# Optimization experiments

Measured on AMD Instinct MI355X. Metric: run time of the kernel, lower is better.

The kernel has to match this reference:

```python
"""One inference step of a 4-layer hybrid decoder trunk (RWKV-7 time mixing || chunked causal gMLP spatial gating).

Each layer: h -> RMSNorm -> ONE combined input projection whose columns are partitioned into
  RWKV-7 branch : r, k, v (D_R each), decay low-rank down (R_W), in-context-rate low-rank down (R_A)
                  [these columns pass through a learned width-2 token shift], SiLU gate (D_R)
  SGU branch    : u, v (D_G each), SiLU gate (D_G)
  merge gates   : gate_a, gate_b (D_MODEL each)
RWKV-7 branch: wkv7 per-token recurrence S_t = S_{t-1}(diag(w_t) - kk_t (kk_t*a_t)^T) + v_t k_t^T, y_t = S_t r_t,
  per-head group norm + bonus term, times SiLU gate, projected to D_MODEL.
SGU branch: u * (W_s LN(v) + b) with W_s a lower-triangular 128x128 position-mixing matrix per channel group
  applied inside 128-aligned chunks, times SiLU gate, projected to D_MODEL.
Merge: sigmoid(gate_a)*A + sigmoid(gate_b)*B, then one output projection, residual add. Final RMSNorm.

Inputs:
  x_prompt    (BATCH, SEQ, D_MODEL)      new sequences, positions 0..SEQ-1
  x_sample    (DEC_BATCH, DEC_SEQ, D_MODEL) new tokens at positions PAST_LEN..PAST_LEN+DEC_SEQ-1
  state_wkv   (DEPTH, DEC_BATCH, H_R, HEAD, HEAD)  RWKV-7 matrix state (value x key) per layer
  state_shift (DEPTH, DEC_BATCH, 1, D_SHIFT)       last pre-shift row of the token-shifted projection columns
  + weights (stacked over DEPTH).
Output tuple:
  y_prompt          (BATCH, SEQ, D_MODEL)
  y_sample          (DEC_BATCH, DEC_SEQ, D_MODEL)
  new_wkv_prompt    (DEPTH, BATCH, H_R, HEAD, HEAD)
  new_shift_prompt  (DEPTH, BATCH, 1, D_SHIFT)
  new_wkv_sample    (DEPTH, DEC_BATCH, H_R, HEAD, HEAD)
  new_shift_sample  (DEPTH, DEC_BATCH, 1, D_SHIFT)
  new_chunk_v_sample(DEPTH, DEC_BATCH, DEC_SEQ, D_G)  normalised SGU v rows of the new chunk
"""
import jax, jax.numpy as jnp
from jax import lax

D_MODEL = 2048
BATCH = 4
SEQ = 2048
DEPTH = 4
DEC_BATCH = 128
DEC_SEQ = 8

HEAD = 64
D_R = D_MODEL // 2
H_R = D_R // HEAD
R_W = 64
R_A = 64
D_SHIFT = 3 * D_R + R_W + R_A
CHUNK = 128
D_G = D_MODEL // 2
N_GROUPS = 8
GW = D_G // N_GROUPS
N_IN = D_SHIFT + D_R + 3 * D_G + 2 * D_MODEL
RMS_EPS = 1e-6
LN_EPS = 1e-5
GN_EPS = 64e-5


def rms_norm(x, g):
    xf = x.astype(jnp.float32)
    y = xf * lax.rsqrt(jnp.mean(xf * xf, axis=-1, keepdims=True) + RMS_EPS)
    return (y * g).astype(x.dtype)


def layer_norm(x, g, b):
    xf = x.astype(jnp.float32)
    mu = jnp.mean(xf, axis=-1, keepdims=True)
    var = jnp.mean(jnp.square(xf - mu), axis=-1, keepdims=True)
    return ((xf - mu) * lax.rsqrt(var + LN_EPS) * g + b).astype(x.dtype)


def wkv7_scan(S0, r, w, k, v, a, b):
    """Per-token RWKV-7 recurrence. r,w,k,v,a,b: (B,T,H,HEAD) f32; S0: (B,H,HEAD_v,HEAD_k)."""
    def step(S, inp):
        r_t, w_t, k_t, v_t, a_t, b_t = inp
        Sa = jnp.einsum('bhvk,bhk->bhv', S, a_t)
        S = S * w_t[:, :, None, :] + Sa[..., None] * b_t[:, :, None, :] + v_t[..., None] * k_t[:, :, None, :]
        y = jnp.einsum('bhvk,bhk->bhv', S, r_t)
        return S, y
    xs = tuple(jnp.swapaxes(t, 0, 1) for t in (r, w, k, v, a, b))
    S, ys = lax.scan(step, S0, xs)
    return S, jnp.swapaxes(ys, 0, 1)


def chunk_spatial_mix(vn, sgu_w, sgu_b):
    """Causal chunked position mixing. vn: (B,T,D_G); chunks of CHUNK start at multiples of CHUNK.
    T is either a multiple of CHUNK (prompt) or < CHUNK (first rows of a new chunk, sample)."""
    Bn, T, _ = vn.shape
    L = CHUNK if T % CHUNK == 0 else T
    C = T // L
    vr = vn.reshape(Bn, C, L, N_GROUPS, GW)
    mask = jnp.tril(jnp.ones((L, L), vn.dtype))
    Wm = sgu_w[:, :L, :L] * mask
    s = jnp.einsum('gts,bcsgd->bctgd', Wm, vr) + jnp.transpose(sgu_b[:, :L])[None, None, :, :, None]
    return s.reshape(Bn, T, D_G)


def mixer_layer(h, shift_prev, S0, norm_g, w_in, shift_mu, w0, w2, a0, a2, k_k, k_a, r_k,
                lnx_g, lnx_b, sgu_ln_g, sgu_ln_b, sgu_w, sgu_b, w_proj_a, w_proj_b, w_out):
    Bn, T, _ = h.shape
    xn = rms_norm(h, norm_g)
    z = xn @ w_in
    zs = z[..., :D_SHIFT]
    zs_prev = jnp.concatenate([shift_prev.astype(z.dtype), zs[:, :-1]], axis=1)
    zs_mix = zs + (zs_prev - zs) * shift_mu
    new_shift = zs[:, -1:]
    r, k, v, wd, ad = jnp.split(zs_mix, [D_R, 2 * D_R, 3 * D_R, 3 * D_R + R_W], axis=-1)
    g_r, u, vg, g_g, gate_a, gate_b = jnp.split(
        z[..., D_SHIFT:], [D_R, D_R + D_G, D_R + 2 * D_G, D_R + 3 * D_G, D_R + 3 * D_G + D_MODEL], axis=-1)

    f32 = jnp.float32
    r, k, v, wd, ad = (t.astype(f32) for t in (r, k, v, wd, ad))
    w_log = -jax.nn.softplus(-(w0 + jnp.tanh(wd) @ w2)) - 0.5
    decay = jnp.exp(-jnp.exp(w_log))
    a_gate = jax.nn.sigmoid(a0 + ad @ a2)
    kk = (k * k_k).reshape(Bn, T, H_R, HEAD)
    kk = kk / jnp.maximum(jnp.linalg.norm(kk, axis=-1, keepdims=True), 1e-12)
    k = k * (1.0 + (a_gate - 1.0) * k_a)
    hs = lambda t: t.reshape(Bn, T, H_R, HEAD)
    rh, kh, vh, ah = hs(r), hs(k), hs(v), hs(a_gate)
    S, y = wkv7_scan(S0.astype(f32), rh, hs(decay), kh, vh, -kk, kk * ah)
    mu = jnp.mean(y, axis=-1, keepdims=True)
    var = jnp.mean(jnp.square(y - mu), axis=-1, keepdims=True)
    y = (y - mu) * lax.rsqrt(var + GN_EPS) * lnx_g.reshape(H_R, HEAD) + lnx_b.reshape(H_R, HEAD)
    y = y + jnp.sum(rh * kh * r_k, axis=-1, keepdims=True) * vh
    y = y.reshape(Bn, T, D_R).astype(h.dtype)
    ya = (y * jax.nn.silu(g_r)) @ w_proj_a

    vn = layer_norm(vg, sgu_ln_g, sgu_ln_b)
    s = chunk_spatial_mix(vn, sgu_w, sgu_b)
    yb = (u * s * jax.nn.silu(g_g)) @ w_proj_b

    m = jax.nn.sigmoid(gate_a) * ya + jax.nn.sigmoid(gate_b) * yb
    return h + m @ w_out, new_shift, S, vn


def setup_inputs(seed: int = 0) -> dict:
    key = jax.random.key(seed)
    ks = jax.random.split(key, 32)
    nrm = lambda k, shape, s: jax.random.normal(k, shape, jnp.float32) * s
    return {
        "x_prompt": nrm(ks[0], (BATCH, SEQ, D_MODEL), 1.0),
        "x_sample": nrm(ks[1], (DEC_BATCH, DEC_SEQ, D_MODEL), 1.0),
        "state_wkv": nrm(ks[2], (DEPTH, DEC_BATCH, H_R, HEAD, HEAD), 0.3),
        "state_shift": nrm(ks[3], (DEPTH, DEC_BATCH, 1, D_SHIFT), 1.0),
        "norm_g": 1.0 + nrm(ks[4], (DEPTH, D_MODEL), 0.05),
        "w_in": nrm(ks[5], (DEPTH, D_MODEL, N_IN), D_MODEL ** -0.5),
        "shift_mu": jax.random.uniform(ks[6], (DEPTH, D_SHIFT), jnp.float32, 0.1, 0.9),
        "w0": nrm(ks[7], (DEPTH, D_R), 0.5),
        "w2": nrm(ks[8], (DEPTH, R_W, D_R), 0.5 * R_W ** -0.5),
        "a0": nrm(ks[9], (DEPTH, D_R), 0.1),
        "a2": nrm(ks[10], (DEPTH, R_A, D_R), R_A ** -0.5),
        "k_k": 0.85 + nrm(ks[11], (DEPTH, D_R), 0.05),
        "k_a": 1.0 + nrm(ks[12], (DEPTH, D_R), 0.05),
        "r_k": nrm(ks[13], (DEPTH, H_R, HEAD), 0.1),
        "lnx_g": 1.0 + nrm(ks[14], (DEPTH, D_R), 0.05),
        "lnx_b": nrm(ks[15], (DEPTH, D_R), 0.02),
        "sgu_ln_g": 1.0 + nrm(ks[16], (DEPTH, D_G), 0.05),
        "sgu_ln_b": nrm(ks[17], (DEPTH, D_G), 0.02),
        "sgu_w": nrm(ks[18], (DEPTH, N_GROUPS, CHUNK, CHUNK), CHUNK ** -0.5),
        "sgu_b": 1.0 + nrm(ks[19], (DEPTH, N_GROUPS, CHUNK), 0.1),
        "w_proj_a": nrm(ks[20], (DEPTH, D_R, D_MODEL), D_R ** -0.5),
        "w_proj_b": nrm(ks[21], (DEPTH, D_G, D_MODEL), D_G ** -0.5),
        "w_out": nrm(ks[22], (DEPTH, D_MODEL, D_MODEL), D_MODEL ** -0.5),
        "final_norm_g": 1.0 + nrm(ks[23], (D_MODEL,), 0.05),
    }


def reference(x_prompt, x_sample, state_wkv, state_shift, norm_g, w_in, shift_mu, w0, w2, a0, a2,
              k_k, k_a, r_k, lnx_g, lnx_b, sgu_ln_g, sgu_ln_b, sgu_w, sgu_b, w_proj_a, w_proj_b,
              w_out, final_norm_g):
    hp, hs = x_prompt, x_sample
    wkv_p, shift_p, wkv_s, shift_s, chunk_v_s = [], [], [], [], []
    shift0 = jnp.zeros((BATCH, 1, D_SHIFT), x_prompt.dtype)
    S0 = jnp.zeros((BATCH, H_R, HEAD, HEAD), jnp.float32)
    for l in range(DEPTH):
        lp = (norm_g[l], w_in[l], shift_mu[l], w0[l], w2[l], a0[l], a2[l], k_k[l], k_a[l], r_k[l],
              lnx_g[l], lnx_b[l], sgu_ln_g[l], sgu_ln_b[l], sgu_w[l], sgu_b[l],
              w_proj_a[l], w_proj_b[l], w_out[l])
        hp, sh_p, S_p, _ = mixer_layer(hp, shift0, S0, *lp)
        hs, sh_s, S_s, vn_s = mixer_layer(hs, state_shift[l], state_wkv[l], *lp)
        wkv_p.append(S_p)
        shift_p.append(sh_p)
        wkv_s.append(S_s.astype(state_wkv.dtype))
        shift_s.append(sh_s.astype(state_shift.dtype))
        chunk_v_s.append(vn_s)
    y_prompt = rms_norm(hp, final_norm_g)
    y_sample = rms_norm(hs, final_norm_g)
    return (y_prompt, y_sample, jnp.stack(wkv_p), jnp.stack(shift_p), jnp.stack(wkv_s),
            jnp.stack(shift_s), jnp.stack(chunk_v_s))
```

## Files before the change

kernel.hip:

```cpp
#include <hip/hip_runtime.h>
#include <hip/hip_cooperative_groups.h>
#include <cstdio>
namespace cg = cooperative_groups;

#ifndef MK_SINGLE
#define MK_SINGLE 1
#endif

#define LAS __attribute__((address_space(3)))
typedef unsigned short bf16_t;
typedef short bf16x8 __attribute__((ext_vector_type(8)));
typedef float f32x4 __attribute__((ext_vector_type(4)));
typedef float f32x2 __attribute__((ext_vector_type(2)));
typedef unsigned u32x4 __attribute__((ext_vector_type(4)));
typedef unsigned u32x2 __attribute__((ext_vector_type(2)));

constexpr int DM = 2048, DEPTH = 4;
constexpr int MP = 8192, MS = 1024, MT = 9216;
constexpr int DSH = 3200;
constexpr int NP = 11520;
constexpr int NIN = 11392;
constexpr int C_R = 0, C_K = 1024, C_V = 2048, C_WD = 3072, C_AD = 3136, C_GR = 3200, C_U = 4224, C_VG = 5248, C_GG = 6272, C_GA = 7296, C_GB = 9344;
constexpr size_t O_YP = 0, O_WKVP = 18874368, O_SHP = 19922944, O_WKVS = 19974144, O_SHS = 53528576, O_CV = 55166976;
constexpr int NPHASE = 1 + 7 * DEPTH;

constexpr int XCD_BAR_WORDS_C = 3456 + 256;
struct Params { const float* in[24]; float* out; char* ws; };
constexpr size_t al256(size_t x) { return (x + 255) & ~(size_t)255; }
constexpr size_t WS_WINT = 0;
constexpr size_t WS_PABT = WS_WINT + al256((size_t)DEPTH * NP * DM * 2);
constexpr size_t WS_WOT = WS_PABT + al256((size_t)DEPTH * DM * DM * 2);
constexpr size_t WS_XN = WS_WOT + al256((size_t)DEPTH * DM * DM * 2);
constexpr size_t WS_Z = WS_XN + al256((size_t)MT * DM * 2);
constexpr size_t WS_VNT = WS_Z + al256((size_t)MT * NP * 2);
constexpr size_t WS_VNTS = WS_VNT + al256((size_t)64 * 1024 * 128 * 2);
constexpr size_t WS_YAB = WS_VNTS + al256((size_t)128 * 1024 * 8 * 2);
constexpr size_t WS_M = WS_YAB + al256((size_t)MT * DM * 2);
constexpr size_t WS_H = WS_M + al256((size_t)MT * DM * 2);
constexpr size_t WS_REC = WS_H + al256((size_t)MT * DM * 4);
constexpr int RECF = 256;
constexpr size_t WS_YBUF = WS_REC + al256((size_t)MT * 16 * RECF * 4);
constexpr size_t WS_PART = WS_YBUF + al256((size_t)MT * 1024 * 4);
constexpr size_t WS_W2T = WS_PART + al256((size_t)2 * MS * DM * 4);
constexpr size_t WS_A2T = WS_W2T + al256((size_t)DEPTH * 1024 * 64 * 2);
constexpr size_t WS_BAR = WS_A2T + al256((size_t)DEPTH * 1024 * 64 * 2);
constexpr size_t WS_END = WS_BAR + al256((size_t)XCD_BAR_WORDS_C * 4);
#define P_X_PROMPT (p.in[0])
#define P_X_SAMPLE (p.in[1])
#define P_STATE_WKV (p.in[2])
#define P_STATE_SHIFT (p.in[3])
#define P_NORM_G (p.in[4])
#define P_W_IN (p.in[5])
#define P_SHIFT_MU (p.in[6])
#define P_W0 (p.in[7])
#define P_W2 (p.in[8])
#define P_A0 (p.in[9])
#define P_A2 (p.in[10])
#define P_K_K (p.in[11])
#define P_K_A (p.in[12])
#define P_R_K (p.in[13])
#define P_LNX_G (p.in[14])
#define P_LNX_B (p.in[15])
#define P_SGU_LN_G (p.in[16])
#define P_SGU_LN_B (p.in[17])
#define P_SGU_W (p.in[18])
#define P_SGU_B (p.in[19])
#define P_W_PROJ_A (p.in[20])
#define P_W_PROJ_B (p.in[21])
#define P_W_OUT (p.in[22])
#define P_FINAL_G (p.in[23])
#define P_WINT ((bf16_t*)(p.ws + WS_WINT))
#define P_PABT ((bf16_t*)(p.ws + WS_PABT))
#define P_WOT ((bf16_t*)(p.ws + WS_WOT))
#define P_XN ((bf16_t*)(p.ws + WS_XN))
#define P_Z ((bf16_t*)(p.ws + WS_Z))
#define P_VNT ((bf16_t*)(p.ws + WS_VNT))
#define P_VNTS ((bf16_t*)(p.ws + WS_VNTS))
#define P_YAB ((bf16_t*)(p.ws + WS_YAB))
#define P_M ((bf16_t*)(p.ws + WS_M))
#define P_H ((float*)(p.ws + WS_H))
#define P_REC ((float*)(p.ws + WS_REC))
#define P_YBUF ((float*)(p.ws + WS_YBUF))
#define P_PART ((float*)(p.ws + WS_PART))
#define P_W2T ((bf16_t*)(p.ws + WS_W2T))
#define P_A2T ((bf16_t*)(p.ws + WS_A2T))

extern __shared__ __attribute__((aligned(16))) unsigned char smem_raw[];

__device__ __forceinline__ int otid() { int t = threadIdx.x; asm volatile("" : "+v"(t)); return t; }
__device__ __forceinline__ float bf2f(bf16_t v) { return __uint_as_float(((unsigned)v) << 16); }
__device__ __forceinline__ float bflo(unsigned v) { return __uint_as_float(v << 16); }
__device__ __forceinline__ float bfhi(unsigned v) { return __uint_as_float(v & 0xffff0000u); }
__device__ __forceinline__ unsigned pk_bf16(float lo, float hi) { unsigned r; asm("v_cvt_pk_bf16_f32 %0, %1, %2" : "=v"(r) : "v"(lo), "v"(hi)); return r; }
template <int CTRL> __device__ __forceinline__ float dppf(float x) { return __int_as_float(__builtin_amdgcn_update_dpp(0, __float_as_int(x), CTRL, 0xF, 0xF, true)); }
__device__ __forceinline__ float red16(float x) { x += dppf<0xB1>(x); x += dppf<0x4E>(x); x += dppf<0x141>(x); x += dppf<0x140>(x); return x; }
__device__ __forceinline__ void red16x2(float& x, float& y) { x += dppf<0xB1>(x); y += dppf<0xB1>(y); x += dppf<0x4E>(x); y += dppf<0x4E>(y); x += dppf<0x141>(x); y += dppf<0x141>(y); x += dppf<0x140>(x); y += dppf<0x140>(y); }
__device__ __forceinline__ float red32(float x) { x = red16(x); x += __shfl_xor(x, 16); return x; }
__device__ __forceinline__ float red64(float x) { x = red16(x); x += __shfl_xor(x, 16); x += __shfl_xor(x, 32); return x; }
__device__ __forceinline__ float sigmoidf_(float x) { return __builtin_amdgcn_rcpf(1.f + __expf(-x)); }
__device__ __forceinline__ float tanhf_(float x) { const float e = __expf(2.f * fminf(fmaxf(x, -15.f), 15.f)); return 1.f - 2.f * __builtin_amdgcn_rcpf(1.f + e); }
__device__ __forceinline__ float siluf_(float x) { return x * __builtin_amdgcn_rcpf(1.f + __expf(-x)); }

namespace pg8 {
constexpr int TAILK = 2;
constexpr int BM = 256, BK = 64, HALF = 128, HTB = HALF * BK * 2, STAGE_BYTES = 8 * HTB, NXCD = 8, WGM = 8;
__device__ __forceinline__ int lds_byte(int r, int c) { const int st = (r >> 4) * 2 + (c >> 5), rr = r & 15, cc = c & 31, ob = rr * 64 + cc * 2; return st * 1024 + (ob ^ (((ob >> 9) & 1) << 5)); }
__device__ __forceinline__ void stage_rc(int b, int& R, int& C) { const int st = b / 1024, sb = b % 1024, swz = sb ^ (((sb >> 9) & 1) << 5); R = (st >> 1) * 16 + swz / 64; C = (st & 1) * 32 + (swz % 64) / 2; }
__device__ __forceinline__ int perm32(int rho) { const int n = rho >> 4, i = rho & 15; return 8 * (i >> 2) + 4 * n + (i & 3); }
struct Unit { int pm, pn, seg, nt, kofs; };
struct Gemm { const bf16_t* A; const bf16_t* Bt; int M, N, K; };
struct StaticOrder {
    int nM, nN, nwg, G, c;
    __device__ void init(int M, int N, int K, int G_, int c_, int split_ = 0, int tail_pm0_ = 0) { nM = M / BM; nN = N / BM; nwg = nM * nN; G = G_; c = c_; split = split_; ntk = K / BK; tail_pm0 = tail_pm0_; }
    int split, ntk;
    int tail_pm0;
    __device__ bool next(int i, Unit& u) const {
        if (tail_pm0 > 0) {
            const int nmain = tail_pm0 * nN; const long L = (long)i * G + c;
            if (L >= nmain) { const long sidx = L - nmain; if (sidx >= (long)(nM - tail_pm0) * nN * TAILK) return false;
                const int tt = (int)(sidx / TAILK), sl = (int)(sidx % TAILK); u.pm = tail_pm0 + tt / nN; u.pn = tt % nN; u.seg = 1 + sl; u.nt = ntk / TAILK; u.kofs = sl * (ntk / TAILK); return true; }
            int wgid = (int)L; { const int q = nmain / NXCD, r = nmain % NXCD, xcd = wgid % NXCD, off = wgid / NXCD; wgid = (xcd < r ? xcd * (q + 1) : r * (q + 1) + (xcd - r) * q) + off; }
            const int nig = WGM * nN, gid = wgid / nig, fm = gid * WGM, gsz = (tail_pm0 - fm) < WGM ? (tail_pm0 - fm) : WGM;
            u.pm = fm + ((wgid % nig) % gsz); u.pn = (wgid % nig) / gsz; u.seg = 0; u.nt = ntk; u.kofs = 0; return true;
        }
        u.seg = split ? (i & 1) : 0; if (split) i >>= 1;
        u.nt = split ? ntk / 2 : ntk; u.kofs = u.seg * u.nt;
        const long L = (long)i * G + c; if (L >= nwg) return false;
        int wgid = (int)L; { const int q = nwg / NXCD, r = nwg % NXCD, xcd = wgid % NXCD, off = wgid / NXCD; wgid = (xcd < r ? xcd * (q + 1) : r * (q + 1) + (xcd - r) * q) + off; }
        const int nig = WGM * nN, gid = wgid / nig, fm = gid * WGM, gsz = (nM - fm) < WGM ? (nM - fm) : WGM;
        u.pm = fm + ((wgid % nig) % gsz); u.pn = (wgid % nig) / gsz; return true;
    }
};

template <class Epi, class Sched>
__device__ __forceinline__ void gemm_phase(LAS unsigned char* lds, const Gemm g, const Sched& S, const Epi& E) {
    const int tid = otid(), wid = __builtin_amdgcn_readfirstlane(tid >> 6), lane = tid & 63, wr = wid >> 2, wc = wid & 3, fr = lane & 15, fq = lane >> 4;
    const int ld = g.K;
    unsigned voffA[2], voffB[2];
#pragma unroll
    for (int i = 0; i < 2; ++i) { int R, C; stage_rc(tid * 16 + i * 8192, R, C); const int Rb = Epi::PERM ? ((R & ~31) + perm32(R & 31)) : R;
        voffA[i] = (unsigned)(R * ld + C) * 2u; voffB[i] = (unsigned)(Rb * ld + C) * 2u; }
    const size_t kstep = (size_t)(BK * 2);
    const size_t hstep = (size_t)HALF * ld * 2;
    const size_t tstep = 2 * hstep;
    const unsigned ldsw = (unsigned)wid * 1024u;
    const int aoff = lds_byte(wr * 64 + fr, fq * 8), boff = lds_byte(wc * 32 + fr, fq * 8);
#define PG8_SA(b, h) (((b) * 2 + (h)) * HTB)
#define PG8_SB(b, h) ((4 + (b) * 2 + (h)) * HTB)
#define PG8_STAGE(bufoff, gbase, voff) do { _Pragma("unroll") for (int _i = 0; _i < 2; ++_i) \
        __builtin_amdgcn_global_load_lds((const unsigned*)((const char*)(gbase) + (voff)[_i]), (LAS unsigned*)(lds + (bufoff) + ldsw + _i * 8192), 16, 0, 0); } while (0)
#define PG8_LDA(dst, b, h) do { _Pragma("unroll") for (int m = 0; m < 4; ++m) _Pragma("unroll") for (int k = 0; k < 2; ++k) dst[m][k] = *(const LAS bf16x8*)(lds + PG8_SA(b, h) + aoff + m * 2048 + k * 1024); } while (0)
#define PG8_LDB(dst, b, h) do { _Pragma("unroll") for (int n = 0; n < 2; ++n) _Pragma("unroll") for (int k = 0; k < 2; ++k) dst[n][k] = *(const LAS bf16x8*)(lds + PG8_SB(b, h) + boff + n * 2048 + k * 1024); } while (0)
#define PG8_MMA(ai, bj, At, Bt) do { __builtin_amdgcn_s_setprio(1); _Pragma("unroll") for (int m = 0; m < 4; ++m) _Pragma("unroll") for (int n = 0; n < 2; ++n) _Pragma("unroll") for (int k = 0; k < 2; ++k) \
        acc[ai][bj][m][n] = __builtin_amdgcn_mfma_f32_16x16x32_bf16(Bt[n][k], At[m][k], acc[ai][bj][m][n], 0, 0, 0); __builtin_amdgcn_s_setprio(0); } while (0)
#define PG8_WAIT_V(n) asm volatile("s_waitcnt vmcnt(" #n ")" ::: "memory")
#define PG8_WAIT_L(n) asm volatile("s_waitcnt lgkmcnt(" #n ")" ::: "memory")
#define PG8_BAR __builtin_amdgcn_s_barrier()
#define PG8_SCHED __builtin_amdgcn_sched_barrier(0)
    Unit cur, nxt; int ui = 0;
    if (!S.next(0, cur)) return;
    f32x4 acc[2][2][4][2];
#pragma unroll
    for (int a = 0; a < 2; ++a)
#pragma unroll
        for (int b = 0; b < 2; ++b)
#pragma unroll
            for (int m = 0; m < 4; ++m)
#pragma unroll
                for (int n = 0; n < 2; ++n) acc[a][b][m][n] = (f32x4){0.f, 0.f, 0.f, 0.f};
    bf16x8 At[4][2], B0[2][2], B1[2][2];
    const char* cA = (const char*)g.A + (size_t)cur.pm * tstep + (size_t)cur.kofs * kstep; const char* cB = (const char*)g.Bt + (size_t)cur.pn * tstep + (size_t)cur.kofs * kstep;
    PG8_STAGE(PG8_SB(0, 0), cB, voffB); PG8_STAGE(PG8_SA(0, 0), cA, voffA); PG8_STAGE(PG8_SB(0, 1), cB + hstep, voffB); PG8_STAGE(PG8_SA(0, 1), cA + hstep, voffA);
    if (wr == 1) PG8_BAR;
    PG8_WAIT_V(4); PG8_BAR;
    PG8_STAGE(PG8_SB(1, 0), cB + kstep, voffB); PG8_STAGE(PG8_SA(1, 0), cA + kstep, voffA); PG8_STAGE(PG8_SB(1, 1), cB + hstep + kstep, voffB);
    PG8_WAIT_V(6); PG8_BAR;
    for (;;) {
        const bool has_next = S.next(ui + 1, nxt);
        const char* nA = has_next ? (const char*)g.A + (size_t)nxt.pm * tstep + (size_t)nxt.kofs * kstep : cA; const char* nB = has_next ? (const char*)g.Bt + (size_t)nxt.pn * tstep + (size_t)nxt.kofs * kstep : cB;
        const int nt = cur.nt;
        for (int t = 0; t < nt; t += 2) {
            const bool last = (t == nt - 2);
            const char* a1 = cA + (size_t)(t + 1) * kstep;
            const char* a2 = last ? nA : cA + (size_t)(t + 2) * kstep; const char* b2 = last ? nB : cB + (size_t)(t + 2) * kstep;
            const char* a3 = a2 + kstep; const char* b3 = b2 + kstep;
            PG8_LDB(B0, 0, 0); PG8_SCHED; PG8_LDA(At, 0, 0); PG8_STAGE(PG8_SA(1, 1), a1 + hstep, voffA);
            PG8_WAIT_L(8); PG8_BAR; PG8_WAIT_L(0); PG8_MMA(0, 0, At, B0); PG8_BAR; PG8_SCHED;
            PG8_LDB(B1, 0, 1); PG8_STAGE(PG8_SB(0, 0), b2, voffB);
            PG8_BAR; PG8_WAIT_L(0); PG8_MMA(0, 1, At, B1); PG8_BAR;
            PG8_LDA(At, 0, 1); PG8_STAGE(PG8_SA(0, 0), a2, voffA);
            PG8_BAR; PG8_WAIT_L(0); PG8_MMA(1, 0, At, B0); PG8_BAR; PG8_SCHED;
            PG8_STAGE(PG8_SB(0, 1), b2 + hstep, voffB);
            PG8_WAIT_V(6); PG8_BAR; PG8_MMA(1, 1, At, B1); PG8_BAR;
            PG8_LDB(B0, 1, 0); PG8_SCHED; PG8_LDA(At, 1, 0); PG8_STAGE(PG8_SA(0, 1), a2 + hstep, voffA);
            PG8_WAIT_L(8); PG8_BAR; PG8_WAIT_L(0); PG8_MMA(0, 0, At, B0); PG8_BAR; PG8_SCHED;
            PG8_LDB(B1, 1, 1); PG8_STAGE(PG8_SB(1, 0), b3, voffB);
            PG8_BAR; PG8_WAIT_L(0); PG8_MMA(0, 1, At, B1); PG8_BAR;
            PG8_LDA(At, 1, 1); PG8_STAGE(PG8_SA(1, 0), a3, voffA);
            PG8_BAR; PG8_WAIT_L(0); PG8_MMA(1, 0, At, B0); PG8_BAR; PG8_SCHED;
            PG8_STAGE(PG8_SB(1, 1), b3 + hstep, voffB);
            PG8_WAIT_V(6); PG8_BAR; PG8_MMA(1, 1, At, B1); PG8_BAR;
        }
        E(acc, cur, wr, wc, fr, fq);
        if (!has_next) break;
        if (!(Epi::SPLIT2 && cur.seg == 0))
#pragma unroll
        for (int a = 0; a < 2; ++a)
#pragma unroll
            for (int b = 0; b < 2; ++b)
#pragma unroll
                for (int m = 0; m < 4; ++m)
#pragma unroll
                    for (int n = 0; n < 2; ++n) acc[a][b][m][n] = (f32x4){0.f, 0.f, 0.f, 0.f};
        cur = nxt; cA = nA; cB = nB; ++ui;
    }
    PG8_WAIT_V(0);
    if (wr == 0) PG8_BAR;
    PG8_BAR;
#undef PG8_SA
#undef PG8_SB
#undef PG8_STAGE
#undef PG8_LDA
#undef PG8_LDB
#undef PG8_MMA
#undef PG8_WAIT_V
#undef PG8_WAIT_L
#undef PG8_BAR
#undef PG8_SCHED
}
}

struct EpiZ {
    static constexpr bool PERM = true, SPLIT2 = false;
    bf16_t* Z;
    __device__ __forceinline__ void operator()(f32x4 (&acc)[2][2][4][2], const pg8::Unit& u, int wr, int wc, int fr, int fq) const {
        const int row0 = u.pm * 256 + wr * 64 + fr, col0 = u.pn * 256 + wc * 32 + 8 * fq;
#pragma unroll
        for (int ai = 0; ai < 2; ++ai)
#pragma unroll
            for (int m = 0; m < 4; ++m) { bf16_t* rowp = Z + (size_t)(row0 + ai * 128 + m * 16) * NP + col0;
#pragma unroll
                for (int bj = 0; bj < 2; ++bj) { const f32x4 v0 = acc[ai][bj][m][0], v1 = acc[ai][bj][m][1];
                    u32x4 o; o[0] = pk_bf16(v0[0], v0[1]); o[1] = pk_bf16(v0[2], v0[3]); o[2] = pk_bf16(v1[0], v1[1]); o[3] = pk_bf16(v1[2], v1[3]);
                    *(u32x4*)(rowp + bj * 128) = o; } }
    }
};
struct EpiMerge {
    static constexpr bool PERM = true, SPLIT2 = true;
    const bf16_t* Z; bf16_t* Mo;
    __device__ __forceinline__ void mid(f32x4 (&acc)[2][2][4][2], const pg8::Unit& u, int wr, int wc, int fr, int fq) const {
        const int row0 = u.pm * 256 + wr * 64 + fr, col0 = u.pn * 256 + wc * 32 + 8 * fq;
#pragma unroll
        for (int ai = 0; ai < 2; ++ai)
#pragma unroll
            for (int m = 0; m < 4; ++m) { const bf16_t* zr = Z + (size_t)(row0 + ai * 128 + m * 16) * NP + col0;
#pragma unroll
                for (int bj = 0; bj < 2; ++bj) { const u32x4 ga = *(const u32x4*)(zr + C_GA + bj * 128), gb = *(const u32x4*)(zr + C_GB + bj * 128);
#pragma unroll
                    for (int q = 0; q < 4; ++q) { const float a0 = bflo(ga[q]), a1 = bfhi(ga[q]), b0 = bflo(gb[q]), b1 = bfhi(gb[q]);
                        const float r0 = (1.f + __expf(-b0)) * __builtin_amdgcn_rcpf(1.f + __expf(-a0)), r1 = (1.f + __expf(-b1)) * __builtin_amdgcn_rcpf(1.f + __expf(-a1));
                        acc[ai][bj][m][q >> 1][(q & 1) * 2] *= r0; acc[ai][bj][m][q >> 1][(q & 1) * 2 + 1] *= r1; } } }
    }
    __device__ __forceinline__ void fin(f32x4 (&acc)[2][2][4][2], const pg8::Unit& u, int wr, int wc, int fr, int fq) const {
        const int row0 = u.pm * 256 + wr * 64 + fr, col0 = u.pn * 256 + wc * 32 + 8 * fq;
#pragma unroll
        for (int ai = 0; ai < 2; ++ai)
#pragma unroll
            for (int m = 0; m < 4; ++m) { const size_t r = (size_t)(row0 + ai * 128 + m * 16); const bf16_t* zr = Z + r * NP + col0; bf16_t* mo = Mo + r * DM + col0;
#pragma unroll
                for (int bj = 0; bj < 2; ++bj) { const u32x4 gb = *(const u32x4*)(zr + C_GB + bj * 128); u32x4 o;
#pragma unroll
                    for (int q = 0; q < 4; ++q) { const float s0 = sigmoidf_(bflo(gb[q])), s1 = sigmoidf_(bfhi(gb[q]));
                        o[q] = pk_bf16(acc[ai][bj][m][q >> 1][(q & 1) * 2] * s0, acc[ai][bj][m][q >> 1][(q & 1) * 2 + 1] * s1); }
                    *(u32x4*)(mo + bj * 128) = o; } }
    }
    __device__ __forceinline__ void operator()(f32x4 (&acc)[2][2][4][2], const pg8::Unit& u, int wr, int wc, int fr, int fq) const {
        if (u.seg == 0) mid(acc, u, wr, wc, fr, fq); else fin(acc, u, wr, wc, fr, fq);
    }
};
struct EpiOut {
    static constexpr bool PERM = false, SPLIT2 = false;
    const float* hp; const float* hs; float* Ho; float* Part;
    __device__ __forceinline__ void operator()(f32x4 (&acc)[2][2][4][2], const pg8::Unit& u, int wr, int wc, int fr, int fq) const {
        const int row0 = u.pm * 256 + wr * 64 + fr, col0 = u.pn * 256 + wc * 32 + 4 * fq;
        if (u.seg) {
            float* pb = Part + ((size_t)(u.seg - 1) * MS + (row0 - MP)) * DM + col0;
#pragma unroll
            for (int ai = 0; ai < 2; ++ai)
#pragma unroll
                for (int m = 0; m < 4; ++m)
#pragma unroll
                    for (int bj = 0; bj < 2; ++bj)
#pragma unroll
                        for (int n = 0; n < 2; ++n) *(f32x4*)(pb + (size_t)(ai * 128 + m * 16) * DM + bj * 128 + n * 16) = acc[ai][bj][m][n];
            return;
        }
        const float* src = (u.pm < 32) ? hp + (size_t)row0 * DM : hs + (size_t)(row0 - MP) * DM;
#pragma unroll
        for (int ai = 0; ai < 2; ++ai)
#pragma unroll
            for (int m = 0; m < 4; ++m) { const size_t ro = (size_t)(ai * 128 + m * 16) * DM + col0; float* dst = Ho + (size_t)row0 * DM + ro;
#pragma unroll
                for (int bj = 0; bj < 2; ++bj)
#pragma unroll
                    for (int n = 0; n < 2; ++n) { const f32x4 o = *(const f32x4*)(src + ro + bj * 128 + n * 16) + acc[ai][bj][m][n]; *(f32x4*)(dst + bj * 128 + n * 16) = o; } }
    }
};

__device__ __forceinline__ void conv_unit(const float* __restrict__ W, int K, int N, int Npad, bf16_t* __restrict__ Wt, int ldt, int unit, int lane) {
    const int nnb = Npad >> 6; const int kb = unit / nnb, nb = unit - kb * nnb;
    const int n = nb * 64 + lane, k0 = kb * 64;
    bf16_t* dst = Wt + (size_t)n * ldt + k0;
    if (n < N) {
        const float* src = W + (size_t)k0 * N + n;
        float v[64];
#pragma unroll
        for (int j = 0; j < 64; ++j) v[j] = src[(size_t)j * N];
#pragma unroll
        for (int kk = 0; kk < 64; kk += 8) { u32x4 o; o[0] = pk_bf16(v[kk], v[kk + 1]); o[1] = pk_bf16(v[kk + 2], v[kk + 3]); o[2] = pk_bf16(v[kk + 4], v[kk + 5]); o[3] = pk_bf16(v[kk + 6], v[kk + 7]);
            *(u32x4*)(dst + kk) = o; }
    } else {
#pragma unroll
        for (int kk = 0; kk < 64; kk += 8) *(u32x4*)(dst + kk) = (u32x4){0u, 0u, 0u, 0u};
    }
}
__device__ void phase_convert(const Params& p, int l, int gw, int nw) {
    const int lane = otid() & 63;
    constexpr int U_IN = (NP / 64) * 32, U_P = 32 * 16, U_O = 32 * 32, U_L = U_IN + 2 * U_P + U_O;
    for (int u = gw; u < U_L; u += nw) {
        int r = u;
        if (r < U_IN) conv_unit(P_W_IN + (size_t)l * DM * NIN, DM, NIN, NP, P_WINT + (size_t)l * NP * DM, DM, r, lane);
        else if ((r -= U_IN) < U_P) conv_unit(P_W_PROJ_A + (size_t)l * 1024 * DM, 1024, DM, DM, P_PABT + (size_t)l * DM * DM, DM, r, lane);
        else if ((r -= U_P) < U_P) conv_unit(P_W_PROJ_B + (size_t)l * 1024 * DM, 1024, DM, DM, P_PABT + (size_t)l * DM * DM + 1024, DM, r, lane);
        else { r -= U_P; conv_unit(P_W_OUT + (size_t)l * DM * DM, DM, DM, DM, P_WOT + (size_t)l * DM * DM, DM, r, lane); }
    }
}

__device__ void phase_rmsnorm(const float* hp, const float* hs, const float* g, bf16_t* obf, float* of32, const float* part, float* hs_w) {
    const int lane = otid() & 63, gw = blockIdx.x * 8 + (otid() >> 6), nw = gridDim.x * 8;
    for (int row = gw; row < MT; row += nw) {
        const f32x4* x = (const f32x4*)(row < MP ? hp + (size_t)row * DM : hs + (size_t)(row - MP) * DM);
        f32x4 v[8]; float ss = 0.f;
#pragma unroll
        for (int i = 0; i < 8; ++i) v[i] = x[lane + 64 * i];
        if (part && row >= MP) {
#pragma unroll
            for (int sl = 0; sl < pg8::TAILK; ++sl) { const f32x4* pp = (const f32x4*)(part + ((size_t)sl * MS + (row - MP)) * DM);
#pragma unroll
                for (int i = 0; i < 8; ++i) v[i] += pp[lane + 64 * i]; }
#pragma unroll
            for (int i = 0; i < 8; ++i) ((f32x4*)(hs_w + (size_t)(row - MP) * DM))[lane + 64 * i] = v[i];
        }
#pragma unroll
        for (int i = 0; i < 8; ++i) ss += v[i][0] * v[i][0] + v[i][1] * v[i][1] + v[i][2] * v[i][2] + v[i][3] * v[i][3];
        ss = red64(ss);
        const float rstd = rsqrtf(ss * (1.f / DM) + 1e-6f);
#pragma unroll
// ... 317 lines not shown
        const f32x4 lg = *(const f32x4*)(P_LNX_G + (size_t)l * 1024 + ch), lb = *(const f32x4*)(P_LNX_B + (size_t)l * 1024 + ch);
        const u32x2 gr = *(const u32x2*)(P_Z + (size_t)row * NP + C_GR + ch);
        const f32x4 yo = d * rs * lg + lb + srk * v4;
        u32x2 o; o[0] = pk_bf16(yo[0] * siluf_(bflo(gr[0])), yo[1] * siluf_(bfhi(gr[0]))); o[1] = pk_bf16(yo[2] * siluf_(bflo(gr[1])), yo[3] * siluf_(bfhi(gr[1])));
        *(u32x2*)(P_YAB + (size_t)row * DM + ch) = o;
    }
}


#define XB_TMO      128
#define XB_XCNT(j)  (256  + 64 * (j))
#define XB_XSUB(j)  (1280 + 64 * (j))
#define XB_XGEN(j)  (2304 + 64 * (j))
#define XB_TOP      3328
#define XB_TOPGEN   3392
#define XCD_BAR_WORDS 3456
#define XB_SPIN_CAP (1u << 20)
__device__ __forceinline__ unsigned xb_ld(unsigned* p)              { return __hip_atomic_load(p, __ATOMIC_RELAXED, __HIP_MEMORY_SCOPE_AGENT); }
__device__ __forceinline__ unsigned xb_add(unsigned* p, unsigned v) { return __hip_atomic_fetch_add(p, v, __ATOMIC_RELAXED, __HIP_MEMORY_SCOPE_AGENT); }
__device__ __forceinline__ unsigned xb_xcc_id() { return (unsigned)__builtin_amdgcn_s_getreg((3 << 11) | 20) & 0xFu; }
#define XB_SPIN(cond, bar) do { unsigned _sp = 0; while (cond) { __builtin_amdgcn_s_sleep(1); \
    if ((++_sp & 255u) == 0u) { if (xb_ld(&(bar)[XB_TMO])) break; if (_sp > XB_SPIN_CAP) { atomicAdd(&(bar)[XB_TMO], 1u); break; } } } } while (0)
struct XcdBarrier { unsigned* bar; unsigned x; volatile LAS unsigned* st; };
__device__ __forceinline__ XcdBarrier xcd_barrier_post(unsigned* bar, volatile LAS unsigned* st) {
    XcdBarrier b; b.bar = bar; b.x = xb_xcc_id(); b.st = st;
    if (threadIdx.x == 0) (void)xb_add(&bar[XB_XCNT(b.x)], 1u);
    return b;
}
__device__ __forceinline__ void xcd_barrier_complete(unsigned* bar, unsigned x, unsigned& nloc, unsigned& nx) {
    const unsigned G = gridDim.x * gridDim.y * gridDim.z;
    unsigned sum, cnt, mine, sp = 0u;
    for (;;) {
        sum = 0u; cnt = 0u; mine = 0u;
#pragma unroll
        for (unsigned j = 0; j < 16; ++j) { const unsigned c = xb_ld(&bar[XB_XCNT(j)]); sum += c; cnt += (c > 0u) ? 1u : 0u; mine = (j == x) ? c : mine; }
        if (sum == G) break;
        __builtin_amdgcn_s_sleep(1);
        if ((++sp & 255u) == 0u) { if (xb_ld(&bar[XB_TMO])) break; if (sp > XB_SPIN_CAP) { atomicAdd(&bar[XB_TMO], 1u); break; } }
    }
    nloc = mine > 0u ? mine : 1u; nx = cnt > 0u ? cnt : 1u;
}
__device__ __forceinline__ void xcd_barrier(const XcdBarrier& b) {
    asm volatile("s_waitcnt vmcnt(0)" ::: "memory");
    __syncthreads();
    if (threadIdx.x == 0) {
        unsigned* bar = b.bar;
        __builtin_amdgcn_s_waitcnt(0);
        unsigned nloc = b.st[0], nx = b.st[1];
        if (nloc == 0u) { xcd_barrier_complete(bar, b.x, nloc, nx); b.st[0] = nloc; b.st[1] = nx; }
        const unsigned old = xb_add(&bar[XB_XSUB(b.x)], 1u);
        const unsigned gen = old / nloc;
        if (old + 1u == (gen + 1u) * nloc) {
            __builtin_amdgcn_fence(__ATOMIC_RELEASE, "agent");
            asm volatile("s_waitcnt vmcnt(0)" ::: "memory");
            const unsigned og = xb_add(&bar[XB_TOP], 1u);
            const unsigned tg = og / nx;
            if (og + 1u == (tg + 1u) * nx) xb_add(&bar[XB_TOPGEN], 1u);
            else XB_SPIN(xb_ld(&bar[XB_TOPGEN]) == tg, bar);
            __builtin_amdgcn_fence(__ATOMIC_ACQUIRE, "agent");
            xb_add(&bar[XB_XGEN(b.x)], 1u);
            asm volatile("s_waitcnt vmcnt(0)" ::: "memory");
        } else {
            XB_SPIN(xb_ld(&bar[XB_XGEN(b.x)]) == gen, bar);
            __builtin_amdgcn_fence(__ATOMIC_ACQUIRE, "agent");
            asm volatile("s_waitcnt vmcnt(0)" ::: "memory");
        }
    }
    __syncthreads();
}

template <int ST> __device__ __forceinline__ void run_stage(const Params& p, int l) {
    LAS unsigned char* lds = (LAS unsigned char*)smem_raw;
    pg8::StaticOrder S;
    if (ST == 7) { { const int gw = blockIdx.x * 8 + (otid() >> 6), lane = otid() & 63;
                     if (gw < 128) { const int l2 = gw >> 5, m2 = (gw >> 4) & 1, u2 = gw & 15;
                         conv_unit((m2 ? P_A2 : P_W2) + (size_t)l2 * 64 * 1024, 64, 1024, 1024, (m2 ? P_A2T : P_W2T) + (size_t)l2 * 1024 * 64, 64, u2, lane); } }
                   { const f32x4* xs = (const f32x4*)P_X_SAMPLE; f32x4* hd = (f32x4*)(P_H + (size_t)MP * DM);
                     for (int i = blockIdx.x * 512 + otid(); i < MS * DM / 4; i += gridDim.x * 512) hd[i] = xs[i]; }
                   phase_convert(p, 0, blockIdx.x * 8 + (otid() >> 6), gridDim.x * 8); phase_rmsnorm(P_X_PROMPT, P_X_SAMPLE, P_NORM_G, P_XN, nullptr, nullptr, nullptr); }
    if (ST == 0) { pg8::Gemm g{P_XN, P_WINT + (size_t)l * NP * DM, MT, NP, DM}; S.init(MT, NP, DM, gridDim.x, blockIdx.x); EpiZ e{P_Z}; pg8::gemm_phase(lds, g, S, e); }
    if (ST == 1) phase_prep(p, l);
    if (ST == 2) phase_scan(p, l);
    if (ST == 3) phase_post(p, l);
    if (ST == 4) { pg8::Gemm g{P_YAB, P_PABT + (size_t)l * DM * DM, MT, DM, DM}; S.init(MT, DM, DM, gridDim.x, blockIdx.x, 1); EpiMerge e{P_Z, P_M}; pg8::gemm_phase(lds, g, S, e); }
    if (ST == 5) { pg8::Gemm g{P_M, P_WOT + (size_t)l * DM * DM, MT, DM, DM}; S.init(MT, DM, DM, gridDim.x, blockIdx.x, 0, MP / 256);
                   EpiOut e{l == 0 ? P_X_PROMPT : P_H, P_H + (size_t)MP * DM, P_H, P_PART}; pg8::gemm_phase(lds, g, S, e); }
    if (ST == 6) { if (l < DEPTH - 1) phase_rmsnorm(P_H, P_H + (size_t)MP * DM, P_NORM_G + (size_t)(l + 1) * DM, P_XN, nullptr, P_PART, P_H + (size_t)MP * DM);
                   else phase_rmsnorm(P_H, P_H + (size_t)MP * DM, P_FINAL_G, nullptr, p.out + O_YP, P_PART, P_H + (size_t)MP * DM); }
}

#if MK_SINGLE
#ifndef REP0
#define REP0 1
#endif
#ifndef REP1
#define REP1 1
#endif
#ifndef REP2
#define REP2 1
#endif
#ifndef REP3
#define REP3 1
#endif
#ifndef REP4
#define REP4 1
#endif
#ifndef REP6
#define REP6 1
#endif
#ifndef REP7
#define REP7 1
#endif
__global__ void __launch_bounds__(512, 2) mega(Params p) {
    cg::grid_group grid = cg::this_grid();
    __shared__ uint4 xb_words;
    if (threadIdx.x == 0) xb_words = make_uint4(0u, 0u, 0u, 0u);
    __syncthreads();
    const XcdBarrier xb = xcd_barrier_post((unsigned*)(p.ws + WS_BAR), (volatile LAS unsigned*)&xb_words);
#define GSYNC() xcd_barrier(xb)
    for (int r = 0; r < REP7; ++r) { run_stage<7>(p, 0); grid.sync(); }
    for (int l = 0; l < DEPTH; ++l) {
        for (int r = 0; r < REP0; ++r) { run_stage<0>(p, l); GSYNC(); }
        for (int r = 0; r < REP1; ++r) { run_stage<1>(p, l); GSYNC(); }
        for (int r = 0; r < REP2; ++r) { run_stage<2>(p, l); GSYNC(); }
        for (int r = 0; r < REP3; ++r) { run_stage<3>(p, l); GSYNC(); }
        for (int r = 0; r < REP4; ++r) { run_stage<4>(p, l); GSYNC(); }
        run_stage<5>(p, l); GSYNC();
        for (int r = 0; r < REP6; ++r) { run_stage<6>(p, l); if (l + 1 < DEPTH || r + 1 < REP6) GSYNC(); }
    }
}
#else
template <int ST> __global__ void __launch_bounds__(512, 2) stage_k(Params p, int l) { run_stage<ST>(p, l); }
#endif

template <class K> static void set_lds(K k, size_t bytes) { (void)hipFuncSetAttribute((const void*)k, hipFuncAttributeMaxDynamicSharedMemorySize, (int)bytes); }

extern "C" void kernel_launch(void* const* d_in, const int* in_sizes, int n_in, void* d_out, int out_size, void* d_ws, size_t ws_size, hipStream_t stream) {
    constexpr size_t kDynLds = 131072;
    static int grid_blocks = 0;
    if (!grid_blocks) {
        int dev = 0, cus = 0;
        (void)hipGetDevice(&dev);
        (void)hipDeviceGetAttribute(&cus, hipDeviceAttributeMultiprocessorCount, dev);
#if MK_SINGLE
        int per_cu = 0;
        set_lds(mega, kDynLds);
        (void)hipOccupancyMaxActiveBlocksPerMultiprocessor(&per_cu, mega, 512, kDynLds);
        if (per_cu < 1) fprintf(stderr, "occupancy query returned %d\n", per_cu);
#else
        set_lds(stage_k<0>, kDynLds); set_lds(stage_k<1>, kDynLds); set_lds(stage_k<2>, kDynLds); set_lds(stage_k<3>, kDynLds);
        set_lds(stage_k<4>, kDynLds); set_lds(stage_k<5>, kDynLds); set_lds(stage_k<6>, kDynLds); set_lds(stage_k<7>, kDynLds);
#endif
        grid_blocks = cus > 0 ? cus : 256;
    }
    Params p{};
    for (int i = 0; i < 24; ++i) p.in[i] = (const float*)d_in[i];
    p.out = (float*)d_out; p.ws = (char*)d_ws;
    if (ws_size < WS_END) fprintf(stderr, "workspace too small: %zu < %zu\n", ws_size, (size_t)WS_END);
#if MK_SINGLE
    (void)hipMemsetAsync(p.ws + WS_BAR, 0, (size_t)XCD_BAR_WORDS_C * 4, stream);
    void* args[] = {&p};
    hipError_t e = hipLaunchCooperativeKernel((void*)mega, dim3(grid_blocks), dim3(512), args, kDynLds, stream);
    if (e != hipSuccess) fprintf(stderr, "cooperative launch failed: %s (grid %d)\n", hipGetErrorString(e), grid_blocks);
#else
    const dim3 G(grid_blocks), B(512);
    hipLaunchKernelGGL(stage_k<7>, G, B, kDynLds, stream, p, 0);
    for (int l = 0; l < DEPTH; ++l) {
        hipLaunchKernelGGL(stage_k<0>, G, B, kDynLds, stream, p, l);
        hipLaunchKernelGGL(stage_k<1>, G, B, kDynLds, stream, p, l);
        hipLaunchKernelGGL(stage_k<2>, G, B, kDynLds, stream, p, l);
        hipLaunchKernelGGL(stage_k<3>, G, B, kDynLds, stream, p, l);
        hipLaunchKernelGGL(stage_k<4>, G, B, kDynLds, stream, p, l);
        hipLaunchKernelGGL(stage_k<5>, G, B, kDynLds, stream, p, l);
        hipLaunchKernelGGL(stage_k<6>, G, B, kDynLds, stream, p, l);
    }
#endif
}
```

Measured before the change: 4.820 ms.

## Replace grid barrier between merge and output GEMMs with per-row-panel ready flags

Removes the grid-wide barrier between the merge-projection GEMM and the output-projection GEMM. Merge epilogue tiles now write through buffer stores and then atomically bump a per-row-panel counter. Output GEMM units poll that counter before loading their A panel, so finished row panels start while others are still being produced. The scheduler gains a full-tile tail mode and a shifted tail so the sample rows are ordered appropriately. The risk is polling overhead and spin waits, plus a bounded timeout that could break silently. Counters accumulate across layers through need=64*(l+1).

```diff
diff --git a/kernel.hip b/kernel.hip
--- a/kernel.hip
+++ b/kernel.hip
@@ -24,7 +24,8 @@
 constexpr size_t O_YP = 0, O_WKVP = 18874368, O_SHP = 19922944, O_WKVS = 19974144, O_SHS = 53528576, O_CV = 55166976;
 constexpr int NPHASE = 1 + 7 * DEPTH;
 
-constexpr int XCD_BAR_WORDS_C = 3456 + 256;
+constexpr int RDY_W0 = 3456 + 256;
+constexpr int XCD_BAR_WORDS_C = RDY_W0 + 36 * 64;
 struct Params { const float* in[24]; float* out; char* ws; };
 constexpr size_t al256(size_t x) { return (x + 255) & ~(size_t)255; }
 constexpr size_t WS_WINT = 0;
@@ -111,24 +112,40 @@
 struct Gemm { const bf16_t* A; const bf16_t* Bt; int M, N, K; };
 struct StaticOrder {
     int nM, nN, nwg, G, c;
-    __device__ void init(int M, int N, int K, int G_, int c_, int split_ = 0, int tail_pm0_ = 0) { nM = M / BM; nN = N / BM; nwg = nM * nN; G = G_; c = c_; split = split_; ntk = K / BK; tail_pm0 = tail_pm0_; }
+    __device__ void init(int M, int N, int K, int G_, int c_, int split_ = 0, int tail_pm0_ = 0) { nM = M / BM; nN = N / BM; nwg = nM * nN; G = G_; c = c_; split = split_; ntk = K / BK; tail_pm0 = tail_pm0_;
+        tail_full = 0; tail_shift = 0; ready = nullptr; need = 0u; }
     int split, ntk;
-    int tail_pm0;
+    int tail_pm0, tail_full, tail_shift;
+    unsigned* ready; unsigned need;
+    __device__ static void map(int wgid, int nM_, int nN_, int& pm, int& pn) {
+        const int nw_ = nM_ * nN_; { const int q = nw_ / NXCD, r = nw_ % NXCD, xcd = wgid % NXCD, off = wgid / NXCD; wgid = (xcd < r ? xcd * (q + 1) : r * (q + 1) + (xcd - r) * q) + off; }
+        const int nig = WGM * nN_, gid = wgid / nig, fm = gid * WGM, gsz = (nM_ - fm) < WGM ? (nM_ - fm) : WGM;
+        pm = fm + ((wgid % nig) % gsz); pn = (wgid % nig) / gsz;
+    }
     __device__ bool next(int i, Unit& u) const {
+        const int sg = split ? (i & 1) : 0; if (split) i >>= 1;
+        const long L = (long)i * G + c;
         if (tail_pm0 > 0) {
-            const int nmain = tail_pm0 * nN; const long L = (long)i * G + c;
-            if (L >= nmain) { const long sidx = L - nmain; if (sidx >= (long)(nM - tail_pm0) * nN * TAILK) return false;
-                const int tt = (int)(sidx / TAILK), sl = (int)(sidx % TAILK); u.pm = tail_pm0 + tt / nN; u.pn = tt % nN; u.seg = 1 + sl; u.nt = ntk / TAILK; u.kofs = sl * (ntk / TAILK); return true; }
-            int wgid = (int)L; { const int q = nmain / NXCD, r = nmain % NXCD, xcd = wgid % NXCD, off = wgid / NXCD; wgid = (xcd < r ? xcd * (q + 1) : r * (q + 1) + (xcd - r) * q) + off; }
-            const int nig = WGM * nN, gid = wgid / nig, fm = gid * WGM, gsz = (tail_pm0 - fm) < WGM ? (tail_pm0 - fm) : WGM;
-            u.pm = fm + ((wgid % nig) % gsz); u.pn = (wgid % nig) / gsz; u.seg = 0; u.nt = ntk; u.kofs = 0; return true;
-        }
-        u.seg = split ? (i & 1) : 0; if (split) i >>= 1;
-        u.nt = split ? ntk / 2 : ntk; u.kofs = u.seg * u.nt;
-        const long L = (long)i * G + c; if (L >= nwg) return false;
-        int wgid = (int)L; { const int q = nwg / NXCD, r = nwg % NXCD, xcd = wgid % NXCD, off = wgid / NXCD; wgid = (xcd < r ? xcd * (q + 1) : r * (q + 1) + (xcd - r) * q) + off; }
-        const int nig = WGM * nN, gid = wgid / nig, fm = gid * WGM, gsz = (nM - fm) < WGM ? (nM - fm) : WGM;
-        u.pm = fm + ((wgid % nig) % gsz); u.pn = (wgid % nig) / gsz; return true;
+            const int nmain = tail_pm0 * nN;
+            if (L < nmain) { map((int)L, tail_pm0, nN, u.pm, u.pn); u.seg = sg; u.nt = split ? ntk / 2 : ntk; u.kofs = sg * u.nt; return true; }
+            const long sidx = L - nmain - tail_shift; if (sidx < 0) return false;
+            if (tail_full) { if (sidx >= (long)(nM - tail_pm0) * nN) return false;
+                u.pm = tail_pm0 + (int)sidx / nN; u.pn = (int)sidx % nN; u.seg = sg; u.nt = split ? ntk / 2 : ntk; u.kofs = sg * u.nt; return true; }
+            if (sidx >= (long)(nM - tail_pm0) * nN * TAILK) return false;
+            const int tt = (int)(sidx / TAILK), sl = (int)(sidx % TAILK); u.pm = tail_pm0 + tt / nN; u.pn = tt % nN; u.seg = 1 + sl; u.nt = ntk / TAILK; u.kofs = sl * (ntk / TAILK); return true;
+        }
+        if (L >= nwg) return false;
+        map((int)L, nM, nN, u.pm, u.pn); u.seg = sg; u.nt = split ? ntk / 2 : ntk; u.kofs = sg * u.nt; return true;
+    }
+    __device__ __forceinline__ void a_ready(const Unit& u) const {
+        if (ready == nullptr) return;
+        if (threadIdx.x < 64) {
+            unsigned polls = 0;
+            while ((unsigned)__builtin_amdgcn_readfirstlane(__hip_atomic_load(ready + 64 * u.pm, __ATOMIC_RELAXED, __HIP_MEMORY_SCOPE_AGENT)) < need) { if (++polls > (1u << 22)) break; __builtin_amdgcn_s_sleep(2); }
+            __builtin_amdgcn_fence(__ATOMIC_ACQUIRE, "agent");
+            asm volatile("s_waitcnt vmcnt(0)" ::: "memory");
+        }
+        asm volatile("" ::: "memory"); __builtin_amdgcn_s_barrier(); asm volatile("" ::: "memory");
     }
 };
 
@@ -159,6 +176,7 @@
 #define PG8_SCHED __builtin_amdgcn_sched_barrier(0)
     Unit cur, nxt; int ui = 0;
     if (!S.next(0, cur)) return;
+    S.a_ready(cur);
     f32x4 acc[2][2][4][2];
 #pragma unroll
     for (int a = 0; a < 2; ++a)
@@ -181,6 +199,7 @@
         const int nt = cur.nt;
         for (int t = 0; t < nt; t += 2) {
             const bool last = (t == nt - 2);
+            if (last && has_next) S.a_ready(nxt);
             const char* a1 = cA + (size_t)(t + 1) * kstep;
             const char* a2 = last ? nA : cA + (size_t)(t + 2) * kstep; const char* b2 = last ? nB : cB + (size_t)(t + 2) * kstep;
             const char* a3 = a2 + kstep; const char* b3 = b2 + kstep;
@@ -247,7 +266,7 @@
 };
 struct EpiMerge {
     static constexpr bool PERM = true, SPLIT2 = true;
-    const bf16_t* Z; bf16_t* Mo;
+    const bf16_t* Z; bf16_t* Mo; unsigned* ready;
     __device__ __forceinline__ void mid(f32x4 (&acc)[2][2][4][2], const pg8::Unit& u, int wr, int wc, int fr, int fq) const {
         const int row0 = u.pm * 256 + wr * 64 + fr, col0 = u.pn * 256 + wc * 32 + 8 * fq;
 #pragma unroll
@@ -263,16 +282,19 @@
     }
     __device__ __forceinline__ void fin(f32x4 (&acc)[2][2][4][2], const pg8::Unit& u, int wr, int wc, int fr, int fq) const {
         const int row0 = u.pm * 256 + wr * 64 + fr, col0 = u.pn * 256 + wc * 32 + 8 * fq;
+        const __amdgpu_buffer_rsrc_t rs = __builtin_amdgcn_make_buffer_rsrc((void*)Mo, 0, MT * DM * 2, 0x00020000);
 #pragma unroll
         for (int ai = 0; ai < 2; ++ai)
 #pragma unroll
-            for (int m = 0; m < 4; ++m) { const size_t r = (size_t)(row0 + ai * 128 + m * 16); const bf16_t* zr = Z + r * NP + col0; bf16_t* mo = Mo + r * DM + col0;
+            for (int m = 0; m < 4; ++m) { const size_t r = (size_t)(row0 + ai * 128 + m * 16); const bf16_t* zr = Z + r * NP + col0; const unsigned mo = (unsigned)((r * DM + col0) * 2);
 #pragma unroll
                 for (int bj = 0; bj < 2; ++bj) { const u32x4 gb = *(const u32x4*)(zr + C_GB + bj * 128); u32x4 o;
 #pragma unroll
                     for (int q = 0; q < 4; ++q) { const float s0 = sigmoidf_(bflo(gb[q])), s1 = sigmoidf_(bfhi(gb[q]));
                         o[q] = pk_bf16(acc[ai][bj][m][q >> 1][(q & 1) * 2] * s0, acc[ai][bj][m][q >> 1][(q & 1) * 2 + 1] * s1); }
-                    *(u32x4*)(mo + bj * 128) = o; } }
+                    __builtin_amdgcn_raw_buffer_store_b128(o, rs, mo + bj * 256, 0, 16); } }
+        asm volatile("s_waitcnt vmcnt(0)" ::: "memory");
+        if (fr == 0 && fq == 0) (void)__hip_atomic_fetch_add(ready + 64 * u.pm, 1u, __ATOMIC_RELAXED, __HIP_MEMORY_SCOPE_AGENT);
     }
     __device__ __forceinline__ void operator()(f32x4 (&acc)[2][2][4][2], const pg8::Unit& u, int wr, int wc, int fr, int fq) const {
         if (u.seg == 0) mid(acc, u, wr, wc, fr, fq); else fin(acc, u, wr, wc, fr, fq);
@@ -756,8 +778,9 @@
     if (ST == 1) phase_prep(p, l);
     if (ST == 2) phase_scan(p, l);
     if (ST == 3) phase_post(p, l);
-    if (ST == 4) { pg8::Gemm g{P_YAB, P_PABT + (size_t)l * DM * DM, MT, DM, DM}; S.init(MT, DM, DM, gridDim.x, blockIdx.x, 1); EpiMerge e{P_Z, P_M}; pg8::gemm_phase(lds, g, S, e); }
+    if (ST == 4) { pg8::Gemm g{P_YAB, P_PABT + (size_t)l * DM * DM, MT, DM, DM}; S.init(MT, DM, DM, gridDim.x, blockIdx.x, 1, MP / 256); S.tail_full = 1; EpiMerge e{P_Z, P_M, (unsigned*)(p.ws + WS_BAR) + RDY_W0}; pg8::gemm_phase(lds, g, S, e); }
     if (ST == 5) { pg8::Gemm g{P_M, P_WOT + (size_t)l * DM * DM, MT, DM, DM}; S.init(MT, DM, DM, gridDim.x, blockIdx.x, 0, MP / 256);
+                   S.tail_shift = 64; S.ready = (unsigned*)(p.ws + WS_BAR) + RDY_W0; S.need = 64u * (unsigned)(l + 1);
                    EpiOut e{l == 0 ? P_X_PROMPT : P_H, P_H + (size_t)MP * DM, P_H, P_PART}; pg8::gemm_phase(lds, g, S, e); }
     if (ST == 6) { if (l < DEPTH - 1) phase_rmsnorm(P_H, P_H + (size_t)MP * DM, P_NORM_G + (size_t)(l + 1) * DM, P_XN, nullptr, P_PART, P_H + (size_t)MP * DM);
                    else phase_rmsnorm(P_H, P_H + (size_t)MP * DM, P_FINAL_G, nullptr, p.out + O_YP, P_PART, P_H + (size_t)MP * DM); }
@@ -798,7 +821,7 @@
         for (int r = 0; r < REP1; ++r) { run_stage<1>(p, l); GSYNC(); }
         for (int r = 0; r < REP2; ++r) { run_stage<2>(p, l); GSYNC(); }
         for (int r = 0; r < REP3; ++r) { run_stage<3>(p, l); GSYNC(); }
-        for (int r = 0; r < REP4; ++r) { run_stage<4>(p, l); GSYNC(); }
+        for (int r = 0; r < REP4; ++r) { run_stage<4>(p, l); }
         run_stage<5>(p, l); GSYNC();
         for (int r = 0; r < REP6; ++r) { run_stage<6>(p, l); if (l + 1 < DEPTH || r + 1 < REP6) GSYNC(); }
     }
```

After: 4.765 ms. About the same (-1.1%).
